# Optimization experiments

Hardware: AMD Instinct MI355X
Metric: run time of the kernel (lower is better)

Reference implementation:

```python
"""Hybrid streaming-encoder trunk: interleaved differential attention / chunkwise retention layers,
each wrapped in a Conformer-style macaron pair of half-step SwiGLU FFNs, with adaLN conditioning.

Inputs:
  x  (BATCH, SEQ, D_MODEL) float32   residual stream
  c  (BATCH, D_MODEL) float32        per-sequence conditioning vector
  plus per-layer parameters (see setup_inputs).
Output:
  (BATCH, SEQ, D_MODEL) float32

Layer i (pre-RMSNorm, adaLN shift/scale/gate from c, plain residual adds):
  x += 1/2 * g1 * SwiGLU_1(mod(norm(x)))
  x += g2 * Mixer_{i mod 2}(mod(norm(x)))     mixer 0 = differential attention + ALiBi,
                                              mixer 1 = multi-scale retention (chunkwise recurrent)
  x += 1/2 * g3 * SwiGLU_2(mod(norm(x)))
followed by one final RMSNorm. All mixers are chunk-causal with CHUNK = 64.
"""
import math
import jax, jax.numpy as jnp
from jax import lax

D_MODEL = 2048
BATCH = 4
SEQ = 4096
DEPTH = 2

CHUNK = 64
Q_BLOCK = 128
N_MIXERS = 2
N_MOD = 9
D_FF = 5632
EPS = 1e-5

DA_HEADS = 8
DA_HEAD_DIM = D_MODEL // (2 * DA_HEADS)
DA_V_DIM = 2 * DA_HEAD_DIM
DA_QKV_WIDTH = 2 * 2 * DA_HEADS * DA_HEAD_DIM + DA_HEADS * DA_V_DIM

RET_HEADS = 8
RET_QK_DIM = D_MODEL // RET_HEADS
RET_V_DIM = 2 * RET_QK_DIM
RET_V_WIDTH = RET_HEADS * RET_V_DIM
RET_PROJ_WIDTH = 2 * RET_HEADS * RET_QK_DIM + 2 * RET_V_WIDTH

N_DA_LAYERS = (DEPTH + 1) // 2
N_RET_LAYERS = DEPTH // 2


F32 = jnp.float32


def rms_norm(x, g):
    xf = x.astype(F32)
    y = xf * lax.rsqrt(jnp.mean(xf * xf, axis=-1, keepdims=True) + EPS)
    return (y * g.astype(F32)).astype(x.dtype)


def head_layer_norm(o, g):
    of = o.astype(F32)
    mu = jnp.mean(of, axis=-1, keepdims=True)
    d = of - mu
    y = d * lax.rsqrt(jnp.mean(d * d, axis=-1, keepdims=True) + EPS)
    return (y * g.astype(F32)).astype(o.dtype)


def modulate(h, shift, scale):
    return h * (1.0 + scale[:, None, :]) + shift[:, None, :]


def swiglu(h, w_in, w_out):
    a, b = jnp.split(h @ w_in, 2, axis=-1)
    return (jax.nn.silu(a) * b) @ w_out


def alibi_slopes(n_heads):
    return jnp.asarray([2.0 ** (-8.0 * (h + 1) / n_heads) for h in range(n_heads)], dtype=F32)


def diff_attention(h, w_qkv, lam, subln_g, w_o, lambda_init):
    """Differential attention with ALiBi and block-causal chunk mask. h (B,S,D)."""
    B, S, _ = h.shape
    H, d = DA_HEADS, DA_HEAD_DIM
    q, k, v = jnp.split(h @ w_qkv, [2 * H * d, 4 * H * d], axis=-1)
    q = q.reshape(B, S, H, 2, d) * (d ** -0.5)
    k = k.reshape(B, S, H, 2, d)
    v = v.reshape(B, S, H, DA_V_DIM)
    lf = lam.astype(F32)
    lam_val = jnp.exp(jnp.sum(lf[0] * lf[1])) - jnp.exp(jnp.sum(lf[2] * lf[3])) + lambda_init
    slopes = alibi_slopes(H)
    pos = jnp.arange(S)
    key_chunk = pos // CHUNK
    nb = S // Q_BLOCK
    qb = q.reshape(B, nb, Q_BLOCK, H, 2, d).transpose(1, 0, 2, 3, 4, 5)

    def block(args):
        q_blk, b_idx = args
        t = b_idx * Q_BLOCK + jnp.arange(Q_BLOCK)
        s = jnp.einsum("bqhnd,bkhnd->bhnqk", q_blk, k).astype(F32)
        dist = jnp.abs(t[:, None] - pos[None, :]).astype(F32)
        s = s - slopes[:, None, None, None] * dist[None, None]
        allowed = key_chunk[None, :] <= (t // CHUNK)[:, None]
        s = jnp.where(allowed, s, -jnp.inf)
        p = jax.nn.softmax(s, axis=-1)
        a = p[:, :, 0] - lam_val * p[:, :, 1]
        return jnp.einsum("bhqk,bkhe->bqhe", a.astype(v.dtype), v)

    o = lax.map(block, (qb, jnp.arange(nb)))
    o = o.transpose(1, 0, 2, 3, 4).reshape(B, S, H, DA_V_DIM)
    o = rms_norm(o, subln_g) * (1.0 - lambda_init)
    return o.reshape(B, S, H * DA_V_DIM) @ w_o


def retention(h, w_qkvg, gn_g, w_o):
    """Multi-scale retention, chunkwise-recurrent form, chunk-causal. h (B,S,D)."""
    B, S, _ = h.shape
    H, dk, dv, C = RET_HEADS, RET_QK_DIM, RET_V_DIM, CHUNK
    nc = S // C
    q, k, v, g = jnp.split(h @ w_qkvg, [H * dk, 2 * H * dk, 2 * H * dk + H * dv], axis=-1)
    q = q.astype(F32).reshape(B, nc, C, H, dk).transpose(1, 0, 3, 2, 4)
    k = (k.astype(F32) * (dk ** -0.5)).reshape(B, nc, C, H, dk).transpose(1, 0, 3, 2, 4)
    v = v.astype(F32).reshape(B, nc, C, H, dv).transpose(1, 0, 3, 2, 4)
    log_gamma = jnp.log(1.0 - 2.0 ** (-5.0 - jnp.arange(H, dtype=F32)))
    idx = jnp.arange(C, dtype=F32)
    inner_decay = jnp.exp(log_gamma[:, None, None] * jnp.abs(idx[:, None] - idx[None, :]))
    q_decay = jnp.exp(log_gamma[:, None] * idx[None, :])[..., None]
    k_decay = jnp.exp(log_gamma[:, None] * (C - idx)[None, :])[..., None]
    chunk_decay = jnp.exp(log_gamma * C)[:, None, None]

    def step(state, inp):
        qc, kc, vc = inp
        inner = jnp.einsum("bhid,bhjd->bhij", qc, kc) * inner_decay
        o = (jnp.einsum("bhij,bhje->bhie", inner, vc)
             + jnp.einsum("bhid,bhde->bhie", qc * q_decay, state))
        state = state * chunk_decay + jnp.einsum("bhjd,bhje->bhde", kc * k_decay, vc)
        return state, o

    state0 = jnp.zeros((B, H, dk, dv), F32)
    _, o = lax.scan(step, state0, (q, k, v))
    o = o.transpose(1, 0, 3, 2, 4).reshape(B, S, H, dv).astype(h.dtype)
    o = head_layer_norm(o, gn_g).reshape(B, S, H * dv)
    return (jax.nn.silu(g) * o) @ w_o


def setup_inputs(seed: int = 0) -> dict:
    key = jax.random.key(seed)
    ks = jax.random.split(key, 20)
    D, F = D_MODEL, D_FF
    nrm = lambda k, shape, s: jax.random.normal(k, shape, F32) * s
    return {
        "x": nrm(ks[0], (BATCH, SEQ, D), 1.0),
        "c": nrm(ks[1], (BATCH, D), 1.0),
        "ada_w": nrm(ks[2], (DEPTH, D, N_MOD * D), 0.5 * D ** -0.5),
        "ada_b": nrm(ks[3], (DEPTH, N_MOD * D), 0.02),
        "norm_g": 1.0 + nrm(ks[4], (DEPTH, 3, D), 0.02),
        "ffn_w_in": nrm(ks[5], (DEPTH, 2, D, 2 * F), D ** -0.5),
        "ffn_w_out": nrm(ks[6], (DEPTH, 2, F, D), F ** -0.5),
        "da_w_qkv": nrm(ks[7], (N_DA_LAYERS, D, DA_QKV_WIDTH), D ** -0.5),
        "da_lambda": nrm(ks[8], (N_DA_LAYERS, 4, DA_HEAD_DIM), 0.1),
        "da_subln_g": 1.0 + nrm(ks[9], (N_DA_LAYERS, DA_V_DIM), 0.02),
        "da_w_o": nrm(ks[10], (N_DA_LAYERS, DA_HEADS * DA_V_DIM, D), (DA_HEADS * DA_V_DIM) ** -0.5),
        "ret_w_qkvg": nrm(ks[11], (N_RET_LAYERS, D, RET_PROJ_WIDTH), D ** -0.5),
        "ret_gn_g": 1.0 + nrm(ks[12], (N_RET_LAYERS, RET_V_DIM), 0.02),
        "ret_w_o": nrm(ks[13], (N_RET_LAYERS, RET_V_WIDTH, D), RET_V_WIDTH ** -0.5),
        "final_g": 1.0 + nrm(ks[14], (D,), 0.02),
    }


def reference(x, c, ada_w, ada_b, norm_g, ffn_w_in, ffn_w_out, da_w_qkv, da_lambda, da_subln_g,
              da_w_o, ret_w_qkvg, ret_gn_g, ret_w_o, final_g):
    cs = jax.nn.silu(c)
    for i in range(DEPTH):
        mod = cs @ ada_w[i] + ada_b[i]
        sh1, sc1, g1, sh2, sc2, g2, sh3, sc3, g3 = jnp.split(mod, N_MOD, axis=-1)
        h = modulate(rms_norm(x, norm_g[i, 0]), sh1, sc1)
        x = x + 0.5 * g1[:, None, :] * swiglu(h, ffn_w_in[i, 0], ffn_w_out[i, 0])
        h = modulate(rms_norm(x, norm_g[i, 1]), sh2, sc2)
        j = i // N_MIXERS
        if i % N_MIXERS == 0:
            lambda_init = 0.8 - 0.6 * math.exp(-0.3 * i)
            y = diff_attention(h, da_w_qkv[j], da_lambda[j], da_subln_g[j], da_w_o[j], lambda_init)
        else:
            y = retention(h, ret_w_qkvg[j], ret_gn_g[j], ret_w_o[j])
        x = x + g2[:, None, :] * y
        h = modulate(rms_norm(x, norm_g[i, 2]), sh3, sc3)
        x = x + 0.5 * g3[:, None, :] * swiglu(h, ffn_w_in[i, 1], ffn_w_out[i, 1])
    return rms_norm(x, final_g)
```

## Files before the change

kernel.hip:

```cpp
#include <hip/hip_runtime.h>
#include <cstdio>
#include <cstdint>
#include <cmath>
namespace pg8 {
#define PG8_LAS __attribute__((address_space(3)))
typedef unsigned short bf16_t;
typedef short bf16x8 __attribute__((ext_vector_type(8)));
typedef float f32x4 __attribute__((ext_vector_type(4)));
typedef unsigned u32x4 __attribute__((ext_vector_type(4)));
constexpr int XS_PANEL = 32 * 16384 + 2048;
constexpr int BM = 256, BK = 64, HALF = 128, HTB = HALF * BK * 2  , STAGE_BYTES = 8 * HTB, NXCD = 8, WGM = 4;

__host__ __device__ __forceinline__ int lds_byte(int r, int c) { const int st = (r >> 4) * 2 + (c >> 5), rr = r & 15, cc = c & 31, ob = rr * 64 + cc * 2; return st * 1024 + (ob ^ (((ob >> 9) & 1) << 5)); }
__host__ __device__ __forceinline__ void stage_rc(int b, int& R, int& C) { const int st = b / 1024, sb = b % 1024, swz = sb ^ (((sb >> 9) & 1) << 5); R = (st >> 1) * 16 + swz / 64; C = (st & 1) * 32 + (swz % 64) / 2; }
__host__ __device__ __forceinline__ int perm32(int rho) { const int n = rho >> 4, i = rho & 15; return 8 * (i >> 2) + 4 * n + (i & 3); }

struct Unit { int pm, pn; };
struct Gemm { const bf16_t* A; const bf16_t* Bt; int M, N, K, lda, ldb, atiled; };

struct StaticOrder {
    int nM, nN, nwg, G, c;
    __host__ __device__ void init(int M, int N, int G_, int c_) { nM = M / BM; nN = N / BM; nwg = nM * nN; G = G_; c = c_; }
    __host__ __device__ bool next(int i, Unit& u) const {
        const long L = (long)i * G + c; if (L >= nwg) return false;
// ... 359 lines not shown
    for (;;) {
        sum = 0u; cnt = 0u; mine = 0u;
#pragma unroll
        for (unsigned j = 0; j < 16; ++j) { const unsigned c = xb_ld(&bar[XB_XCNT(j)]); sum += c; cnt += (c > 0u) ? 1u : 0u; mine = (j == x) ? c : mine; }
        if (sum == G) break;
        __builtin_amdgcn_s_sleep(1);
        if ((++sp & 255u) == 0u) { if (xb_ld(&bar[XB_TMO])) break; if (sp > XB_SPIN_CAP) { atomicAdd(&bar[XB_TMO], 1u); break; } }
    }
    nloc = mine > 0u ? mine : 1u; nx = cnt > 0u ? cnt : 1u;
}

__device__ __forceinline__ void xcd_barrier(const XcdBarrier& b) {
    asm volatile("s_waitcnt vmcnt(0)" ::: "memory");
    __syncthreads();
    if (threadIdx.x == 0) {
        unsigned* bar = b.bar;
        __builtin_amdgcn_s_waitcnt(0);
        unsigned nloc = b.st[0], nx = b.st[1];
        if (nloc == 0u) { xcd_barrier_complete(bar, b.x, nloc, nx); b.st[0] = nloc; b.st[1] = nx; }
        const unsigned old = xb_add(&bar[XB_XSUB(b.x)], 1u);
        const unsigned gen = old / nloc;
        if (old + 1u == (gen + 1u) * nloc) {
            __builtin_amdgcn_fence(__ATOMIC_RELEASE, "agent");
            asm volatile("s_waitcnt vmcnt(0)" ::: "memory");
            const unsigned og = xb_add(&bar[XB_TOP], 1u);
            const unsigned tg = og / nx;
            if (og + 1u == (tg + 1u) * nx) xb_add(&bar[XB_TOPGEN], 1u);
            else XB_SPIN(xb_ld(&bar[XB_TOPGEN]) == tg, bar);
            __builtin_amdgcn_fence(__ATOMIC_ACQUIRE, "agent");
            xb_add(&bar[XB_XGEN(b.x)], 1u);
            asm volatile("s_waitcnt vmcnt(0)" ::: "memory");
        } else {
            XB_SPIN(xb_ld(&bar[XB_XGEN(b.x)]) == gen, bar);
            __builtin_amdgcn_fence(__ATOMIC_ACQUIRE, "agent");
            asm volatile("s_waitcnt vmcnt(0)" ::: "memory");
        }
    }
    __syncthreads();
}


struct Frame {
    LAS unsigned char* lds;
    volatile LAS unsigned* MISC;
    gu32* ctl;
    int tid, lane, wave, G;
};
__device__ __forceinline__ float wave_sum(float v) {
#pragma unroll
    for (int o = 1; o < 64; o <<= 1) v += __shfl_xor(v, o);
    return v;
}

__device__ __forceinline__ void mod_phase(Frame& F, const float* c, const float* ada_w, const float* ada_b, float* mod) {
    LAS float* cs = (LAS float*)F.lds;
    LAS float* red = (LAS float*)(F.lds + 32768);
    for (int i = F.tid; i < NB * DM; i += NWAVES * 64) { const float v = c[i]; cs[i] = v / (1.0f + __expf(-v)); }
    __syncthreads();
    const int cg = F.tid % 36, ks = F.tid / 36;
    for (int cb = blockIdx.x; cb < 256; cb += F.G) {
        const int layer = cb >> 7, col0 = (cb & 127) * 144;
        if (ks < 14) {
            const float* W = ada_w + (size_t)layer * DM * NMOD + col0 + cg * 4;
            f32x4 a0 = {0.f, 0.f, 0.f, 0.f}, a1 = a0, a2 = a0, a3 = a0;
#pragma unroll 4
            for (int k = ks; k < DM; k += 14) {
                const f32x4 w = *(const f32x4*)(W + (size_t)k * NMOD);
                a0 += w * cs[k]; a1 += w * cs[DM + k]; a2 += w * cs[2 * DM + k]; a3 += w * cs[3 * DM + k];
            }
            LAS f32x4* r = (LAS f32x4*)(red + (ks * 4) * 144 + cg * 4);
            r[0] = a0; r[36] = a1; r[72] = a2; r[108] = a3;
        }
        __syncthreads();
        for (int o = F.tid; o < 4 * 144; o += NWAVES * 64) {
            const int b = o / 144, cc = o % 144; float s = 0.f;
#pragma unroll
            for (int k2 = 0; k2 < 14; ++k2) s += red[(k2 * 4 + b) * 144 + cc];
            mod[(size_t)(layer * NB + b) * NMOD + col0 + cc] = s + ada_b[(size_t)layer * NMOD + col0 + cc];
        }
        __syncthreads();
    }
}
__device__ __forceinline__ size_t wt_off(int n, int k, int K) { return (size_t)(n >> 8) * ((size_t)(K >> 6) * 16384 + 2048) + (size_t)(k >> 6) * 16384 + (size_t)(n & 255) * 64 + (k & 63); }
__device__ __forceinline__ void transpose_item(const float* W, int K, int N, bf16* WT, int ldk, int mode, LAS float* scr, int item, int lane) {
    const int nblk = N / 32, kb = item / nblk, nb = item % nblk, k0 = 64 * kb, n0 = 32 * nb;
#pragma unroll 8
    for (int i = 0; i < 32; ++i) { const int kk = 2 * i + (lane >> 5); scr[kk * 33 + (lane & 31)] = W[(size_t)(k0 + kk) * N + n0 + (lane & 31)]; }
    LDS_WAIT(); asm volatile("" ::: "memory");
    int r0 = n0;
    if (mode == 1) { const int up = n0 >= FF ? 1 : 0, j = n0 - up * FF; r0 = (j >> 7) * 256 + up * 128 + (j & 127); }
    const int c = lane & 7;
#pragma unroll
    for (int j = 0; j < 4; ++j) { const int n = (lane >> 3) + 8 * j; const LAS float* s = scr + (8 * c) * 33 + n;
        v4u o; o.x = pk2(s[0 * 33], s[1 * 33]); o.y = pk2(s[2 * 33], s[3 * 33]); o.z = pk2(s[4 * 33], s[5 * 33]); o.w = pk2(s[6 * 33], s[7 * 33]);
        *(GAS v4u*)(WT + wt_off(r0 + n, k0 + 8 * c, K)) = o; }
    LDS_WAIT(); asm volatile("" ::: "memory");
}
struct WPtrs { const float *w_in, *w_out, *w_qkv, *w_oda, *w_qkvg, *w_oret; unsigned char* ws; };
__device__ __forceinline__ void convert_phase(Frame& F, const WPtrs& P) {
    LAS float* scr = (LAS float*)(F.lds + F.wave * 16384);
    const int gw = blockIdx.x * NWAVES + F.wave, NGW = F.G * NWAVES;
    constexpr int I_IN = (DM / 64) * (FF2 / 32), I_OUT = (FF / 64) * (DM / 32), I_QKV = (DM / 64) * (NQKV / 32), I_ODA = (DM / 64) * (DM / 32), I_QKVG = (DM / 64) * (NPROJ / 32), I_ORET = (RVW / 64) * (DM / 32);
    constexpr int NITEMS = 4 * I_IN + 4 * I_OUT + I_QKV + I_ODA + I_QKVG + I_ORET;
    for (int it = gw; it < NITEMS; it += NGW) {
        int r = it;
        if (r < 4 * I_IN) { const int f = r / I_IN; transpose_item(P.w_in + (size_t)f * DM * FF2, DM, FF2, (bf16*)(P.ws + WS_WIN + f * WIN_BYTES), LDH, 1, scr, r % I_IN, F.lane); continue; } r -= 4 * I_IN;
        if (r < 4 * I_OUT) { const int f = r / I_OUT; transpose_item(P.w_out + (size_t)f * FF * DM, FF, DM, (bf16*)(P.ws + WS_WOUT + f * WOUT_BYTES), LDF, 0, scr, r % I_OUT, F.lane); continue; } r -= 4 * I_OUT;
        if (r < I_QKV) { transpose_item(P.w_qkv, DM, NQKV, (bf16*)(P.ws + WS_WQKV), LDH, 0, scr, r, F.lane); continue; } r -= I_QKV;
        if (r < I_ODA) { transpose_item(P.w_oda, DM, DM, (bf16*)(P.ws + WS_WODA), LDH, 0, scr, r, F.lane); continue; } r -= I_ODA;
        if (r < I_QKVG) { transpose_item(P.w_qkvg, DM, NPROJ, (bf16*)(P.ws + WS_WQKVG), LDH, 0, scr, r, F.lane); continue; } r -= I_QKVG;
        transpose_item(P.w_oret, RVW, DM, (bf16*)(P.ws + WS_WORET), LDR, 0, scr, r, F.lane);
    }
}
constexpr int BIASP = 12288;
__device__ __forceinline__ void pre_phase(Frame& F, const float* A_x_in, const float* A_norm_g, const float* A_mod, unsigned char* A_ws) {
    float* gsm = (float*)(A_ws + WS_GSM); float* bias = (float*)(A_ws + WS_BIAS); float* ssq = (float*)(A_ws + WS_SSQ); bf16* Hb = (bf16*)(A_ws + WS_H);
    const int gw = blockIdx.x * NWAVES + F.wave, NGW = F.G * NWAVES;
    for (int i = blockIdx.x * (NWAVES * 64) + F.tid; i < 6 * NB * DM; i += F.G * NWAVES * 64) {
        const int s = i / (NB * DM), b = (i / DM) % NB, col = i % DM, layer = s / 3, j = s % 3;
        gsm[i] = A_norm_g[(size_t)s * DM + col] * (1.0f + A_mod[(size_t)(layer * NB + b) * NMOD + (3 * j + 1) * DM + col]);
    }
    for (int m = gw; m < M; m += NGW) {
        const int b = m >> 12;
        const f32x4* sc4 = (const f32x4*)(A_mod + (size_t)b * NMOD + DM); const f32x4* g4 = (const f32x4*)A_norm_g;
        const f32x4* xr = (const f32x4*)(A_x_in + (size_t)m * DM);
        f32x4 v[8]; float ss = 0.f;
#pragma unroll
        for (int j = 0; j < 8; ++j) { v[j] = xr[F.lane + 64 * j]; ss += (v[j].x * v[j].x + v[j].y * v[j].y) + (v[j].z * v[j].z + v[j].w * v[j].w); }
        ss = wave_sum(ss);
        if (F.lane == 0) ssq[m] = ss;
        bf16* o = Hb + (size_t)(m >> 8) * pg8::XS_PANEL + (size_t)(m & 255) * 64;
#pragma unroll
        for (int j = 0; j < 8; ++j) { const int c4 = F.lane + 64 * j, col = 4 * c4; const f32x4 y = v[j] * (g4[c4] * (sc4[c4] + 1.0f));
            v2u w; w.x = pk2(y.x, y.y); w.y = pk2(y.z, y.w); *(v2u*)(o + (size_t)(col >> 6) * 16384 + (col & 63)) = w; }
    }
    for (int s = 0; s < 6; ++s) {
        const int layer = s / 3, j = s % 3;
        const bf16* Wt; int N;
        if (s == 1) { Wt = (const bf16*)(A_ws + WS_WQKV); N = NQKV; } else if (s == 4) { Wt = (const bf16*)(A_ws + WS_WQKVG); N = NPROJ; }
        else { const int f = (s == 0) ? 0 : (s == 2) ? 1 : (s == 3) ? 2 : 3; Wt = (const bf16*)(A_ws + WS_WIN + (size_t)f * WIN_BYTES); N = FF2; }
        float sh[4][32];
#pragma unroll
        for (int b = 0; b < 4; ++b)
#pragma unroll
            for (int jj = 0; jj < 4; ++jj) { const float* sp = A_mod + (size_t)(layer * NB + b) * NMOD + (3 * j) * DM + 8 * F.lane + 512 * jj;
                const f32x4 a = *(const f32x4*)sp, c = *(const f32x4*)(sp + 4);
                sh[b][8 * jj + 0] = a.x; sh[b][8 * jj + 1] = a.y; sh[b][8 * jj + 2] = a.z; sh[b][8 * jj + 3] = a.w; sh[b][8 * jj + 4] = c.x; sh[b][8 * jj + 5] = c.y; sh[b][8 * jj + 6] = c.z; sh[b][8 * jj + 7] = c.w; }
        for (int n = gw; n < N; n += NGW) {
            const bf16* wr = Wt + wt_off(n, 8 * (F.lane & 7), DM) + (size_t)(F.lane >> 3) * 16384;
            float a0 = 0.f, a1 = 0.f, a2 = 0.f, a3 = 0.f;
#pragma unroll
            for (int jj = 0; jj < 4; ++jj) { const v4u wv = *(const v4u*)(wr + (size_t)(8 * jj) * 16384);
                const float w0 = bflo(wv.x), w1 = bfhi(wv.x), w2 = bflo(wv.y), w3 = bfhi(wv.y), w4 = bflo(wv.z), w5 = bfhi(wv.z), w6 = bflo(wv.w), w7 = bfhi(wv.w);
#define PRE_DOT(acc, b) acc += w0 * sh[b][8 * jj] + w1 * sh[b][8 * jj + 1] + w2 * sh[b][8 * jj + 2] + w3 * sh[b][8 * jj + 3] + w4 * sh[b][8 * jj + 4] + w5 * sh[b][8 * jj + 5] + w6 * sh[b][8 * jj + 6] + w7 * sh[b][8 * jj + 7]
                PRE_DOT(a0, 0); PRE_DOT(a1, 1); PRE_DOT(a2, 2); PRE_DOT(a3, 3);
#undef PRE_DOT
            }
            a0 = wave_sum(a0); a1 = wave_sum(a1); a2 = wave_sum(a2); a3 = wave_sum(a3);
            if (F.lane == 0) { float* bo = bias + (size_t)(s * NB) * BIASP + n; bo[0] = a0; bo[BIASP] = a1; bo[2 * BIASP] = a2; bo[3 * BIASP] = a3; }
        }
    }
}
__device__ __forceinline__ void ssq_reduce(Frame& F, const float* part, float* ssq) {
    for (int row = blockIdx.x * (NWAVES * 64) + F.tid; row < M; row += F.G * NWAVES * 64) { float s = 0.f;
#pragma unroll
        for (int k = 0; k < 32; ++k) s += part[(size_t)k * M + row];
        ssq[row] = s; }
}
__device__ __forceinline__ void ssq_pair(Frame& F, const float* part, float* ssq, int pa, int pb) {
    const int pm = (F.tid < 256) ? pa : pb;
    if (pm >= 0) { const int row = pm * 256 + (F.tid & 255); float s = 0.f;
#pragma unroll
        for (int k = 0; k < 32; ++k) s += part[(size_t)k * M + row];
        ssq[row] = s; }
}
template <class Sched> __device__ __forceinline__ void ssq_local(Frame& F, const Sched& S, const float* part, float* ssq) {
    int p0 = -1, p1 = -1; pg8::Unit u;
    for (int i = 0; S.next(i, u); ++i) {
        if (u.pm == p0 || u.pm == p1) continue;
        if (p0 < 0) p0 = u.pm; else if (p1 < 0) p1 = u.pm; else { ssq_pair(F, part, ssq, p0, p1); p0 = u.pm; p1 = -1; }
    }
    ssq_pair(F, part, ssq, p0, p1);
    asm volatile("s_waitcnt vmcnt(0)" ::: "memory");
    __syncthreads();
}
__device__ __forceinline__ void final_phase(Frame& F, const unsigned short* xh, float* out, const float* g) {
    const int gw = blockIdx.x * NWAVES + F.wave, NGW = F.G * NWAVES;
    for (int m = gw; m < M; m += NGW) {
        const unsigned short* xr = xh + (size_t)(m >> 8) * 8 * 65536 + (size_t)(m & 255) * 256 + 4 * F.lane;
        f32x4 v[8]; float ss = 0.f;
#pragma unroll
        for (int j = 0; j < 8; ++j) { const v2u h = *(const v2u*)(xr + (size_t)j * 65536); const pg8::f32x2 a = pg8::unpk_f16(h.x), c = pg8::unpk_f16(h.y);
            v[j] = (f32x4){a.x, a.y, c.x, c.y}; ss += (v[j].x * v[j].x + v[j].y * v[j].y) + (v[j].z * v[j].z + v[j].w * v[j].w); }
        const float rstd = 1.0f / sqrtf(wave_sum(ss) * (1.0f / DM) + EPS);
        f32x4* orow = (f32x4*)(out + (size_t)m * DM); const f32x4* g4 = (const f32x4*)g;
#pragma unroll
        for (int j = 0; j < 8; ++j) orow[F.lane + 64 * j] = (v[j] * rstd) * g4[F.lane + 64 * j];
    }
}

constexpr size_t WS_KMAX = 65536;
__device__ __forceinline__ void att_kmax_phase(Frame& F, const bf16* qkv, unsigned* kmax) {
    const int gw = blockIdx.x * NWAVES + F.wave, NGW = F.G * NWAVES;
    for (int r8 = gw; r8 < M / 8; r8 += NGW) {
        float mx = 0.f;
        for (int j = 0; j < 8; ++j) { const v4u* kp = (const v4u*)(qkv + (size_t)(8 + (F.lane >> 3)) * PJT + (size_t)(r8 * 8 + j) * 256 + 32 * (F.lane & 7)); float ss = 0.f;
#pragma unroll
            for (int u = 0; u < 4; ++u) { const v4u kk = kp[u];
                ss += bflo(kk.x) * bflo(kk.x) + bfhi(kk.x) * bfhi(kk.x) + bflo(kk.y) * bflo(kk.y) + bfhi(kk.y) * bfhi(kk.y) + bflo(kk.z) * bflo(kk.z) + bfhi(kk.z) * bfhi(kk.z) + bflo(kk.w) * bflo(kk.w) + bfhi(kk.w) * bfhi(kk.w); }
            ss += __shfl_xor(ss, 1); ss += __shfl_xor(ss, 2); mx = fmaxf(mx, ss); }
        if ((F.lane & 3) == 0) atomicMax(kmax + ((r8 * 8) >> 12) * 16 + (F.lane >> 2), __float_as_uint(mx));
    }
}
namespace attp {
typedef short bf16x8 __attribute__((ext_vector_type(8)));
typedef short s16x4 __attribute__((ext_vector_type(4)));
typedef float f32x16 __attribute__((ext_vector_type(16)));
constexpr int KTILE = 2 * 32 * 256;
constexpr int VSTR = 1088, VTILE = 16 * VSTR;
constexpr int PSTREAM = 2 * 1024 + 256 + 16;
constexpr int K_OFF = 0, V_OFF = 3 * KTILE, P_OFF = V_OFF + 4 * VTILE, LQ_OFF = P_OFF + 2 * 4 * PSTREAM, SUBG_OFF = LQ_OFF + 4 * 32 * 4, MARG_OFF = SUBG_OFF + 1024, END_OFF = MARG_OFF + 16;
static_assert(END_OFF <= MISC_OFF && 2 * 128 * 64 * 4 <= P_OFF, "attention LDS map");
__device__ __forceinline__ s16x4 vtr(const LAS char* p) { return __builtin_bit_cast(s16x4, __builtin_amdgcn_ds_read_tr16_b64_v4i16((LAS s16x4*)p)); }
__device__ __forceinline__ float hmax(float v) { auto rr = __builtin_amdgcn_permlane32_swap(__float_as_uint(v), __float_as_uint(v), false, false); return fmaxf(__uint_as_float(rr[0]), __uint_as_float(rr[1])); }
__device__ __forceinline__ float hsum(float v) { auto rr = __builtin_amdgcn_permlane32_swap(__float_as_uint(v), __float_as_uint(v), false, false); return __uint_as_float(rr[0]) + __uint_as_float(rr[1]); }
__device__ __forceinline__ bf16x8 pack8(const f32x16& p, int s) {
    v4u w; w.x = pg8::cvt_pk_bf16(p[8 * s + 0], p[8 * s + 1]); w.y = pg8::cvt_pk_bf16(p[8 * s + 2], p[8 * s + 3]); w.z = pg8::cvt_pk_bf16(p[8 * s + 4], p[8 * s + 5]); w.w = pg8::cvt_pk_bf16(p[8 * s + 6], p[8 * s + 7]);
    return __builtin_bit_cast(bf16x8, w);
}
}
__device__ __forceinline__ void att_pc_phase(Frame& F, const bf16* qkv, bf16* ao, const float* lam, const float* subg, const float* kmax) {
    using namespace attp;
    __builtin_amdgcn_s_waitcnt(0x0F70);
    LAS char* L = (LAS char*)F.lds;
    const int lane = F.lane, r = lane & 31, hh = lane >> 5, w = F.wave;
    const bool producer = w < 4; const int st = w & 3, map = st >> 1, rg = st & 1;
    if (w == 0) {
        const float s1 = wave_sum(lam[lane] * lam[128 + lane] + lam[64 + lane] * lam[192 + lane]);
        const float s2 = wave_sum(lam[256 + lane] * lam[384 + lane] + lam[320 + lane] * lam[448 + lane]);
        if (lane == 0) F.MISC[16] = __float_as_uint(expf(s1) - expf(s2) + LAMBDA_INIT0);
    }
    if (F.tid < 256) ((LAS float*)(L + SUBG_OFF))[F.tid] = subg[F.tid] * (1.0f - LAMBDA_INIT0);
    __syncthreads();
// ... 236 lines not shown
            }
            RET_BAR1();
            asm volatile("s_waitcnt vmcnt(5)" : "+v"(qr[0]), "+v"(qr[1]), "+v"(qr[2]), "+v"(qr[3]) :: "memory");
#pragma unroll
            for (int i = 0; i < 4; ++i) *(LAS v4u*)(L + QB_OFF + (4 * w + i) * TS + lane * 16) = qr[i];
            const int n2 = n + 2 < 64 ? n + 2 : 63;
            if (w >= 4) {
                { const unsigned va_ = (unsigned)(uintptr_t)(L + vb_off + vtr_l + eb * 64), pa_ = (unsigned)(uintptr_t)(L + pr_l + ib * 128);
                  asm volatile("s_nop 4\n\tds_read_b64_tr_b16 v[200:201], %[v] offset:0\n\tds_read_b64_tr_b16 v[202:203], %[v] offset:4352\n\tds_read_b128 v[204:207], %[p] offset:0\n\tds_read_b64_tr_b16 v[208:209], %[v] offset:256\n\tds_read_b64_tr_b16 v[210:211], %[v] offset:4608\n\tds_read_b128 v[212:215], %[p] offset:32\n\tds_read_b64_tr_b16 v[216:217], %[v] offset:512\n\tds_read_b64_tr_b16 v[218:219], %[v] offset:4864\n\tds_read_b128 v[220:223], %[p] offset:64\n\tds_read_b64_tr_b16 v[224:225], %[v] offset:768\n\tds_read_b64_tr_b16 v[226:227], %[v] offset:5120\n\tds_read_b128 v[228:231], %[p] offset:96\n\ts_waitcnt lgkmcnt(9)\n\tv_mfma_f32_32x32x16_bf16 %[t], v[200:203], v[204:207], %[t]\n\ts_waitcnt lgkmcnt(6)\n\tv_mfma_f32_32x32x16_bf16 %[t], v[208:211], v[212:215], %[t]\n\ts_waitcnt lgkmcnt(3)\n\tv_mfma_f32_32x32x16_bf16 %[t], v[216:219], v[220:223], %[t]\n\ts_waitcnt lgkmcnt(0)\n\tv_mfma_f32_32x32x16_bf16 %[t], v[224:227], v[228:231], %[t]\n\ts_nop 15" : [t] "+v"(t) : [v] "v"(va_), [p] "v"(pa_) : "memory", "v200", "v201", "v202", "v203", "v204", "v205", "v206", "v207", "v208", "v209", "v210", "v211", "v212", "v213", "v214", "v215", "v216", "v217", "v218", "v219", "v220", "v221", "v222", "v223", "v224", "v225", "v226", "v227", "v228", "v229", "v230", "v231"); }
                const int osoff = ((rowbase + 64 * n) * LDR + h * 512 + sl * 64 + 32 * eb) * 2;
#pragma unroll
                for (int g = 0; g < 4; ++g) { v2u wv; wv.x = pk2(t[4 * g + 0], t[4 * g + 1]); wv.y = pk2(t[4 * g + 2], t[4 * g + 3]);
                    bstore8(sd_ro, wv, ovoff, osoff + 16 * g); }
            }
#pragma unroll
            for (int ks = 0; ks < 4; ++ks) qr[ks] = bload16(sd_proj, lo_qk, qtile_b + (n2 * 64 + 4 * w + ks) * 512);
            { const unsigned ka_ = (unsigned)(uintptr_t)(L + kb_off + ktr_l), va_ = (unsigned)(uintptr_t)(L + vb_off + vtr_l);
              asm volatile("s_nop 4\n\tds_read_b64_tr_b16 v[200:201], %[k] offset:0\n\tds_read_b64_tr_b16 v[202:203], %[k] offset:4160\n\tds_read_b64_tr_b16 v[204:205], %[v] offset:0\n\tds_read_b64_tr_b16 v[206:207], %[v] offset:4352\n\tds_read_b64_tr_b16 v[208:209], %[v] offset:64\n\tds_read_b64_tr_b16 v[210:211], %[v] offset:4416\n\tds_read_b64_tr_b16 v[212:213], %[k] offset:16640\n\tds_read_b64_tr_b16 v[214:215], %[k] offset:20800\n\tds_read_b64_tr_b16 v[216:217], %[v] offset:256\n\tds_read_b64_tr_b16 v[218:219], %[v] offset:4608\n\tds_read_b64_tr_b16 v[220:221], %[v] offset:320\n\tds_read_b64_tr_b16 v[222:223], %[v] offset:4672\n\ts_waitcnt lgkmcnt(6)\n\tv_mfma_f32_32x32x16_bf16 %[c0], v[204:207], v[200:203], %[c0]\n\tv_mfma_f32_32x32x16_bf16 %[c1], v[208:211], v[200:203], %[c1]\n\tds_read_b64_tr_b16 v[224:225], %[k] offset:512\n\tds_read_b64_tr_b16 v[226:227], %[k] offset:4672\n\tds_read_b64_tr_b16 v[228:229], %[v] offset:512\n\tds_read_b64_tr_b16 v[230:231], %[v] offset:4864\n\tds_read_b64_tr_b16 v[232:233], %[v] offset:576\n\tds_read_b64_tr_b16 v[234:235], %[v] offset:4928\n\ts_waitcnt lgkmcnt(6)\n\tv_mfma_f32_32x32x16_bf16 %[c0], v[216:219], v[212:215], %[c0]\n\tv_mfma_f32_32x32x16_bf16 %[c1], v[220:223], v[212:215], %[c1]\n\tds_read_b64_tr_b16 v[200:201], %[k] offset:17152\n\tds_read_b64_tr_b16 v[202:203], %[k] offset:21312\n\tds_read_b64_tr_b16 v[204:205], %[v] offset:768\n\tds_read_b64_tr_b16 v[206:207], %[v] offset:5120\n\tds_read_b64_tr_b16 v[208:209], %[v] offset:832\n\tds_read_b64_tr_b16 v[210:211], %[v] offset:5184\n\ts_waitcnt lgkmcnt(6)\n\tv_mfma_f32_32x32x16_bf16 %[c0], v[228:231], v[224:227], %[c0]\n\tv_mfma_f32_32x32x16_bf16 %[c1], v[232:235], v[224:227], %[c1]\n\ts_waitcnt lgkmcnt(0)\n\tv_mfma_f32_32x32x16_bf16 %[c0], v[204:207], v[200:203], %[c0]\n\tv_mfma_f32_32x32x16_bf16 %[c1], v[208:211], v[200:203], %[c1]\n\ts_nop 15" : [c0] "+v"(acc[0]), [c1] "+v"(acc[1]) : [k] "v"(ka_), [v] "v"(va_) : "memory", "v200", "v201", "v202", "v203", "v204", "v205", "v206", "v207", "v208", "v209", "v210", "v211", "v212", "v213", "v214", "v215", "v216", "v217", "v218", "v219", "v220", "v221", "v222", "v223", "v224", "v225", "v226", "v227", "v228", "v229", "v230", "v231", "v232", "v233", "v234", "v235"); }
            RET_ST_WRITE();
        }
#undef RET_ST_WRITE
#undef RET_ISSUE_V
#undef RET_ISSUE_QK
#undef RET_QLOAD
#undef RET_ISSUE_PIECE
    }
    RET_BAR0();
}

__device__ __forceinline__ void retfin_phase(Frame& F, const bf16* ro, const bf16* proj, const float* gn, bf16* rg) {
    const int gw = blockIdx.x * NWAVES + F.wave, NGW = F.G * NWAVES;
    const f32x4 g0 = *(const f32x4*)(gn + F.lane * 8), g1 = *(const f32x4*)(gn + F.lane * 8 + 4);
    for (int m = gw; m < M; m += NGW) {
        v4u ov[8], gv[8];
#pragma unroll
        for (int h = 0; h < 8; ++h) { ov[h] = *(const v4u*)(ro + (size_t)m * LDR + h * 512 + F.lane * 8); gv[h] = *(const v4u*)(proj + (size_t)(32 + 2 * h + (F.lane >> 5)) * PJT + (size_t)m * 256 + (F.lane & 31) * 8); }
#pragma unroll
        for (int h = 0; h < 8; ++h) {
            float x[8] = {bflo(ov[h].x), bfhi(ov[h].x), bflo(ov[h].y), bfhi(ov[h].y), bflo(ov[h].z), bfhi(ov[h].z), bflo(ov[h].w), bfhi(ov[h].w)};
            const float gt[8] = {bflo(gv[h].x), bfhi(gv[h].x), bflo(gv[h].y), bfhi(gv[h].y), bflo(gv[h].z), bfhi(gv[h].z), bflo(gv[h].w), bfhi(gv[h].w)};
            float s = 0.f;
#pragma unroll
            for (int k = 0; k < 8; ++k) s += x[k];
            const float mu = wave_sum(s) * (1.0f / 512.0f); float q = 0.f;
#pragma unroll
            for (int k = 0; k < 8; ++k) { x[k] -= mu; q += x[k] * x[k]; }
            const float rstd = 1.0f / sqrtf(wave_sum(q) * (1.0f / 512.0f) + EPS);
            v4u w; w.x = pk2(x[0] * rstd * g0.x * gt[0], x[1] * rstd * g0.y * gt[1]); w.y = pk2(x[2] * rstd * g0.z * gt[2], x[3] * rstd * g0.w * gt[3]);
            w.z = pk2(x[4] * rstd * g1.x * gt[4], x[5] * rstd * g1.y * gt[5]); w.w = pk2(x[6] * rstd * g1.z * gt[6], x[7] * rstd * g1.w * gt[7]);
            *(v4u*)(rg + (size_t)m * LDR + h * 512 + F.lane * 8) = w;
        }
    }
}

constexpr int NPH = 18;
struct Args { const float* in[15]; float* out; unsigned char* ws; int ph_lo, ph_hi; };
static_assert(sizeof(Args) == 17 * 8 + 8, "Args has no padding");
__global__ void __launch_bounds__(NWAVES * 64, 2) mk_fwd(Args args) {
    extern __shared__ __attribute__((aligned(16))) unsigned char lds[];
    Frame F;
    F.lds = (LAS unsigned char*)lds;
    F.MISC = (volatile LAS unsigned*)(F.lds + MISC_OFF);
    F.tid = threadIdx.x; F.lane = F.tid & 63; F.wave = __builtin_amdgcn_readfirstlane(F.tid >> 6);
    F.G = gridDim.x;
    unsigned char* ws = args.ws;
    F.ctl = (gu32*)(ws + WS_CTL);
    if (F.tid < 64) F.MISC[F.tid] = 0u;
    __syncthreads();
    XcdBarrier bar; bar.bar = (unsigned*)(F.ctl + CW_BAR); bar.x = 0; bar.st = nullptr;
    if (MK_ONE_LAUNCH) bar = xcd_barrier_post((unsigned*)(F.ctl + CW_BAR), F.MISC + 8);
    const int lo = args.ph_lo, hi = args.ph_hi;
#define IN(k) (lo <= (k) && (k) < hi)
#define SEAM(k) do { if (IN(k) && IN((k) + 1)) xcd_barrier(bar); } while (0)
    const float* x_in = args.in[0]; const float* c_in = args.in[1]; const float* ada_w = args.in[2]; const float* ada_b = args.in[3]; const float* norm_g = args.in[4];
    const float* da_lambda = args.in[8]; const float* da_subln = args.in[9]; const float* ret_gn = args.in[12]; const float* final_g = args.in[14];
    float* xres = args.out;
    unsigned short* XH = (unsigned short*)(ws + WS_XH);
    float* mod = (float*)(ws + WS_MOD);
    bf16* Hb = (bf16*)(ws + WS_H); bf16* BIG = (bf16*)(ws + WS_BIG); bf16* AO = (bf16*)(ws + WS_AO); bf16* RO = (bf16*)(ws + WS_RO);
    LAS unsigned char* glds = F.lds + RING_OFF;

    if (IN(0)) {
        mod_phase(F, c_in, ada_w, ada_b, mod);
        WPtrs P{args.in[5], args.in[6], args.in[7], args.in[10], args.in[11], args.in[13], ws};
        convert_phase(F, P);
    }
    SEAM(0);
    if (IN(1)) pre_phase(F, x_in, norm_g, mod, ws);
    SEAM(1);
    float* gsm = (float*)(ws + WS_GSM); float* biasv = (float*)(ws + WS_BIAS); float* ssq = (float*)(ws + WS_SSQ);
    float* PART = (float*)(ws + WS_AO - 2 * MiB);
#define GATE_OF(s) (mod + (size_t)((s) / 3) * NB * NMOD + (3 * ((s) % 3) + 2) * DM)
#define FFN_BLOCK(PH, f, s, XIN, NEXT, SN, FIRST) \
    if (IN(PH)) { pg8::Gemm g{Hb, (const bf16*)(ws + WS_WIN + (f) * WIN_BYTES), M, FF2, DM, LDH, LDH, 1}; pg8::StaticOrder S; S.init(M, FF2, F.G, (int)blockIdx.x); if ((s) != 0) ssq_local(F, S, PART, ssq + (size_t)(s) * M); \
        pg8::EpiSwiglu E{BIG, LDF, ssq + (size_t)(s) * M, biasv + (size_t)(s) * NB * BIASP, BIASP}; pg8::gemm_phase<pg8::EpiSwiglu, pg8::StaticOrder, PG8_ALIGN, PG8_SP2>(glds, g, S, E); } \
    SEAM(PH); \
    if (IN((PH) + 1)) { pg8::Gemm g{BIG, (const bf16*)(ws + WS_WOUT + (f) * WOUT_BYTES), M, DM, FF, LDF, LDF, 1}; pg8::StaticOrder S; S.init(M, DM, F.G, (int)blockIdx.x); \
        pg8::EpiResid<NEXT, FIRST> E{(XIN), XH, GATE_OF(s), Hb, gsm + (size_t)(SN) * NB * DM, PART, NMOD, LDH, 0.5f, 0}; \
        pg8::gemm_phase<pg8::EpiResid<NEXT, FIRST>, pg8::StaticOrder, PG8_ALIGN, PG8_SP2>(glds, g, S, E); } \
    SEAM((PH) + 1);

    FFN_BLOCK(2, 0, 0, x_in, true, 1, true)
    if (IN(4)) { pg8::Gemm g{Hb, (const bf16*)(ws + WS_WQKV), M, NQKV, DM, LDH, LDH, 1}; pg8::StaticOrder S; S.init(M, NQKV, F.G, (int)blockIdx.x); ssq_local(F, S, PART, ssq + (size_t)1 * M);
        pg8::EpiProj<0> E{BIG, LDQ, QSCALE, ssq + (size_t)1 * M, biasv + (size_t)1 * NB * BIASP, BIASP}; pg8::gemm_phase<pg8::EpiProj<0>, pg8::StaticOrder, PG8_ALIGN, PG8_SP2>(glds, g, S, E); }
    SEAM(4);
    if (IN(5)) { att_kmax_phase(F, BIG, (unsigned*)(ws + WS_KMAX)); xcd_barrier(bar); att_pc_phase(F, BIG, AO, da_lambda, da_subln, (const float*)(ws + WS_KMAX)); }
    SEAM(5);
    if (IN(6)) { pg8::Gemm g{AO, (const bf16*)(ws + WS_WODA), M, DM, DM, LDH, LDH, 0}; pg8::StaticOrder S; S.init(M, DM, F.G, (int)blockIdx.x);
        pg8::EpiResid<true, false> E{XH, XH, GATE_OF(1), Hb, gsm + (size_t)2 * NB * DM, PART, NMOD, LDH, 1.0f, 0};
        pg8::gemm_phase<pg8::EpiResid<true, false>, pg8::StaticOrder, PG8_ALIGN, PG8_SP2>(glds, g, S, E); }
    SEAM(6);
    FFN_BLOCK(7, 1, 2, XH, true, 3, false)
    FFN_BLOCK(9, 2, 3, XH, true, 4, false)
    if (IN(11)) { pg8::Gemm g{Hb, (const bf16*)(ws + WS_WQKVG), M, NPROJ, DM, LDH, LDH, 1}; pg8::StaticOrder S; S.init(M, NPROJ, F.G, (int)blockIdx.x); ssq_local(F, S, PART, ssq + (size_t)4 * M);
        pg8::EpiProj<1> E{BIG, LDP, 1.0f, ssq + (size_t)4 * M, biasv + (size_t)4 * NB * BIASP, BIASP}; pg8::gemm_phase<pg8::EpiProj<1>, pg8::StaticOrder, PG8_ALIGN, PG8_SP2>(glds, g, S, E); }
    SEAM(11);
    if (IN(12)) ret_phase(F, BIG, RO);
    SEAM(12);
    if (IN(13)) retfin_phase(F, RO, BIG, ret_gn, AO);
    SEAM(13);
    if (IN(14)) { pg8::Gemm g{AO, (const bf16*)(ws + WS_WORET), M, DM, RVW, LDR, LDR, 0}; pg8::StaticOrder S; S.init(M, DM, F.G, (int)blockIdx.x);
        pg8::EpiResid<true, false> E{XH, XH, GATE_OF(4), Hb, gsm + (size_t)5 * NB * DM, PART, NMOD, LDH, 1.0f, 0};
        pg8::gemm_phase<pg8::EpiResid<true, false>, pg8::StaticOrder, PG8_ALIGN, PG8_SP2>(glds, g, S, E); }
    SEAM(14);
    FFN_BLOCK(15, 3, 5, XH, false, 0, false)
    if (IN(17)) final_phase(F, XH, xres, final_g);
#undef IN
#undef SEAM
#undef GATE_OF
#undef FFN_BLOCK
}

extern "C" void kernel_launch(void* const* d_in, const int* in_sizes, int n_in, void* d_out, int out_size, void* d_ws, size_t ws_size, hipStream_t stream) {
    static int grid = 0;
    if (grid == 0) {
        if (n_in != 15 || in_sizes[0] != M * DM || out_size != M * DM || ws_size < WS_END) { fprintf(stderr, "kernel_launch: unexpected shapes: n_in %d in0 %d out %d ws %zu (need %zu)\n", n_in, n_in > 0 ? in_sizes[0] : -1, out_size, ws_size, (size_t)WS_END); grid = -1; return; }
        int dev = 0, cus = 0, per_cu = 0;
        if (hipGetDevice(&dev) != hipSuccess || hipDeviceGetAttribute(&cus, hipDeviceAttributeMultiprocessorCount, dev) != hipSuccess) { fprintf(stderr, "kernel_launch: device query failed\n"); grid = -1; return; }
        if (hipFuncSetAttribute((const void*)mk_fwd, hipFuncAttributeMaxDynamicSharedMemorySize, LDS_BYTES) != hipSuccess) { fprintf(stderr, "kernel_launch: hipFuncSetAttribute failed\n"); grid = -1; return; }
        if (hipOccupancyMaxActiveBlocksPerMultiprocessor(&per_cu, (const void*)mk_fwd, NWAVES * 64, LDS_BYTES) != hipSuccess || per_cu < 1) fprintf(stderr, "kernel_launch: note: occupancy query reports %d workgroups per CU\n", per_cu);
        (void)hipGetLastError();
        grid = cus;
    }
    if (grid < 0) return;
    if (hipMemsetAsync((char*)d_ws + WS_CTL, 0, CTL_ZERO_BYTES, stream) != hipSuccess) { fprintf(stderr, "kernel_launch: memset failed\n"); return; }
    Args a{};
    for (int i = 0; i < 15; ++i) a.in[i] = (const float*)d_in[i];
    a.out = (float*)d_out; a.ws = (unsigned char*)d_ws;
#if MK_ONE_LAUNCH
    a.ph_lo = 0; a.ph_hi = NPH;
    hipLaunchKernelGGL(mk_fwd, dim3(grid), dim3(NWAVES * 64), LDS_BYTES, stream, a);
#else
    for (int p = 0; p < NPH; ++p) { a.ph_lo = p; a.ph_hi = p + 1; hipLaunchKernelGGL(mk_fwd, dim3(grid), dim3(NWAVES * 64), LDS_BYTES, stream, a); }
#endif
    const hipError_t le = hipPeekAtLastError();
    if (le != hipSuccess) fprintf(stderr, "kernel_launch: launch failed: %s\n", hipGetErrorName(le));
}
```

Before: 6.373 ms.

## Fuse shift-bias dot products into weight conversion with per-k-block partials

Moves the per-layer shift·W bias computation out of the pre-phase and into the weight transpose/convert pass. Each transpose item now forms partial dot products of its converted bf16 weights with the adaLN shift vectors. The partials go to a scratch region, and the pre-phase reduces them over the 32 k-blocks. This avoids re-reading the converted weights from global memory in the pre-phase, but it adds a grid barrier between mod_phase and convert_phase, plus extra shuffles and scratch writes.

After: 6.368 ms. Within noise of the previous version (-0.1%).

```diff
diff --git a/kernel.hip b/kernel.hip
--- a/kernel.hip
+++ b/kernel.hip
@@ -465,7 +465,8 @@
     }
 }
 __device__ __forceinline__ size_t wt_off(int n, int k, int K) { return (size_t)(n >> 8) * ((size_t)(K >> 6) * 16384 + 2048) + (size_t)(k >> 6) * 16384 + (size_t)(n & 255) * 64 + (k & 63); }
-__device__ __forceinline__ void transpose_item(const float* W, int K, int N, bf16* WT, int ldk, int mode, LAS float* scr, int item, int lane) {
+constexpr int BIASP = 12288;
+__device__ __forceinline__ void transpose_item(const float* W, int K, int N, bf16* WT, int ldk, int mode, LAS float* scr, int item, int lane, const float* shp, float* part) {
     const int nblk = N / 32, kb = item / nblk, nb = item % nblk, k0 = 64 * kb, n0 = 32 * nb;
 #pragma unroll 8
     for (int i = 0; i < 32; ++i) { const int kk = 2 * i + (lane >> 5); scr[kk * 33 + (lane & 31)] = W[(size_t)(k0 + kk) * N + n0 + (lane & 31)]; }
@@ -473,13 +474,26 @@
     int r0 = n0;
     if (mode == 1) { const int up = n0 >= FF ? 1 : 0, j = n0 - up * FF; r0 = (j >> 7) * 256 + up * 128 + (j & 127); }
     const int c = lane & 7;
+    f32x4 sa[4], sb[4];
+    if (shp) {
+#pragma unroll
+        for (int b = 0; b < 4; ++b) { const float* q = shp + (size_t)b * NMOD + k0 + 8 * c; sa[b] = *(const f32x4*)q; sb[b] = *(const f32x4*)(q + 4); } }
 #pragma unroll
     for (int j = 0; j < 4; ++j) { const int n = (lane >> 3) + 8 * j; const LAS float* s = scr + (8 * c) * 33 + n;
         v4u o; o.x = pk2(s[0 * 33], s[1 * 33]); o.y = pk2(s[2 * 33], s[3 * 33]); o.z = pk2(s[4 * 33], s[5 * 33]); o.w = pk2(s[6 * 33], s[7 * 33]);
-        *(GAS v4u*)(WT + wt_off(r0 + n, k0 + 8 * c, K)) = o; }
+        *(GAS v4u*)(WT + wt_off(r0 + n, k0 + 8 * c, K)) = o;
+        if (shp) {
+            const float w0 = bflo(o.x), w1 = bfhi(o.x), w2 = bflo(o.y), w3 = bfhi(o.y), w4 = bflo(o.z), w5 = bfhi(o.z), w6 = bflo(o.w), w7 = bfhi(o.w);
+#pragma unroll
+            for (int b = 0; b < 4; ++b) {
+                float d = ((w0 * sa[b].x + w1 * sa[b].y) + (w2 * sa[b].z + w3 * sa[b].w)) + ((w4 * sb[b].x + w5 * sb[b].y) + (w6 * sb[b].z + w7 * sb[b].w));
+                d += __shfl_xor(d, 1); d += __shfl_xor(d, 2); d += __shfl_xor(d, 4);
+                if (c == 0) part[(size_t)(kb * 4 + b) * BIASP + r0 + n] = d; }
+        } }
     LDS_WAIT(); asm volatile("" ::: "memory");
 }
-struct WPtrs { const float *w_in, *w_out, *w_qkv, *w_oda, *w_qkvg, *w_oret; unsigned char* ws; };
+struct WPtrs { const float *w_in, *w_out, *w_qkv, *w_oda, *w_qkvg, *w_oret; unsigned char* ws; const float* mod; float* part; };
+constexpr size_t PARTS = (size_t)32 * 4 * BIASP;
 __device__ __forceinline__ void convert_phase(Frame& F, const WPtrs& P) {
     LAS float* scr = (LAS float*)(F.lds + F.wave * 16384);
     const int gw = blockIdx.x * NWAVES + F.wave, NGW = F.G * NWAVES;
@@ -487,15 +501,15 @@
     constexpr int NITEMS = 4 * I_IN + 4 * I_OUT + I_QKV + I_ODA + I_QKVG + I_ORET;
     for (int it = gw; it < NITEMS; it += NGW) {
         int r = it;
-        if (r < 4 * I_IN) { const int f = r / I_IN; transpose_item(P.w_in + (size_t)f * DM * FF2, DM, FF2, (bf16*)(P.ws + WS_WIN + f * WIN_BYTES), LDH, 1, scr, r % I_IN, F.lane); continue; } r -= 4 * I_IN;
-        if (r < 4 * I_OUT) { const int f = r / I_OUT; transpose_item(P.w_out + (size_t)f * FF * DM, FF, DM, (bf16*)(P.ws + WS_WOUT + f * WOUT_BYTES), LDF, 0, scr, r % I_OUT, F.lane); continue; } r -= 4 * I_OUT;
-        if (r < I_QKV) { transpose_item(P.w_qkv, DM, NQKV, (bf16*)(P.ws + WS_WQKV), LDH, 0, scr, r, F.lane); continue; } r -= I_QKV;
-        if (r < I_ODA) { transpose_item(P.w_oda, DM, DM, (bf16*)(P.ws + WS_WODA), LDH, 0, scr, r, F.lane); continue; } r -= I_ODA;
-        if (r < I_QKVG) { transpose_item(P.w_qkvg, DM, NPROJ, (bf16*)(P.ws + WS_WQKVG), LDH, 0, scr, r, F.lane); continue; } r -= I_QKVG;
-        transpose_item(P.w_oret, RVW, DM, (bf16*)(P.ws + WS_WORET), LDR, 0, scr, r, F.lane);
-    }
-}
-constexpr int BIASP = 12288;
+        if (r < 4 * I_IN) { const int f = r / I_IN, sl_ = (f == 0) ? 0 : (f == 1) ? 2 : (f == 2) ? 3 : 5;
+            transpose_item(P.w_in + (size_t)f * DM * FF2, DM, FF2, (bf16*)(P.ws + WS_WIN + f * WIN_BYTES), LDH, 1, scr, r % I_IN, F.lane, P.mod + (size_t)((sl_ / 3) * NB) * NMOD + (3 * (sl_ % 3)) * DM, P.part + sl_ * PARTS); continue; } r -= 4 * I_IN;
+        if (r < 4 * I_OUT) { const int f = r / I_OUT; transpose_item(P.w_out + (size_t)f * FF * DM, FF, DM, (bf16*)(P.ws + WS_WOUT + f * WOUT_BYTES), LDF, 0, scr, r % I_OUT, F.lane, nullptr, nullptr); continue; } r -= 4 * I_OUT;
+        if (r < I_QKV) { transpose_item(P.w_qkv, DM, NQKV, (bf16*)(P.ws + WS_WQKV), LDH, 0, scr, r, F.lane, P.mod + (size_t)(0 * NB) * NMOD + 3 * DM, P.part + 1 * PARTS); continue; } r -= I_QKV;
+        if (r < I_ODA) { transpose_item(P.w_oda, DM, DM, (bf16*)(P.ws + WS_WODA), LDH, 0, scr, r, F.lane, nullptr, nullptr); continue; } r -= I_ODA;
+        if (r < I_QKVG) { transpose_item(P.w_qkvg, DM, NPROJ, (bf16*)(P.ws + WS_WQKVG), LDH, 0, scr, r, F.lane, P.mod + (size_t)(1 * NB) * NMOD + 3 * DM, P.part + 4 * PARTS); continue; } r -= I_QKVG;
+        transpose_item(P.w_oret, RVW, DM, (bf16*)(P.ws + WS_WORET), LDR, 0, scr, r, F.lane, nullptr, nullptr);
+    }
+}
 __device__ __forceinline__ void pre_phase(Frame& F, const float* A_x_in, const float* A_norm_g, const float* A_mod, unsigned char* A_ws) {
     float* gsm = (float*)(A_ws + WS_GSM); float* bias = (float*)(A_ws + WS_BIAS); float* ssq = (float*)(A_ws + WS_SSQ); bf16* Hb = (bf16*)(A_ws + WS_H);
     const int gw = blockIdx.x * NWAVES + F.wave, NGW = F.G * NWAVES;
@@ -517,31 +531,13 @@
         for (int j = 0; j < 8; ++j) { const int c4 = F.lane + 64 * j, col = 4 * c4; const f32x4 y = v[j] * (g4[c4] * (sc4[c4] + 1.0f));
             v2u w; w.x = pk2(y.x, y.y); w.y = pk2(y.z, y.w); *(v2u*)(o + (size_t)(col >> 6) * 16384 + (col & 63)) = w; }
     }
-    for (int s = 0; s < 6; ++s) {
-        const int layer = s / 3, j = s % 3;
-        const bf16* Wt; int N;
-        if (s == 1) { Wt = (const bf16*)(A_ws + WS_WQKV); N = NQKV; } else if (s == 4) { Wt = (const bf16*)(A_ws + WS_WQKVG); N = NPROJ; }
-        else { const int f = (s == 0) ? 0 : (s == 2) ? 1 : (s == 3) ? 2 : 3; Wt = (const bf16*)(A_ws + WS_WIN + (size_t)f * WIN_BYTES); N = FF2; }
-        float sh[4][32];
-#pragma unroll
-        for (int b = 0; b < 4; ++b)
-#pragma unroll
-            for (int jj = 0; jj < 4; ++jj) { const float* sp = A_mod + (size_t)(layer * NB + b) * NMOD + (3 * j) * DM + 8 * F.lane + 512 * jj;
-                const f32x4 a = *(const f32x4*)sp, c = *(const f32x4*)(sp + 4);
-                sh[b][8 * jj + 0] = a.x; sh[b][8 * jj + 1] = a.y; sh[b][8 * jj + 2] = a.z; sh[b][8 * jj + 3] = a.w; sh[b][8 * jj + 4] = c.x; sh[b][8 * jj + 5] = c.y; sh[b][8 * jj + 6] = c.z; sh[b][8 * jj + 7] = c.w; }
-        for (int n = gw; n < N; n += NGW) {
-            const bf16* wr = Wt + wt_off(n, 8 * (F.lane & 7), DM) + (size_t)(F.lane >> 3) * 16384;
-            float a0 = 0.f, a1 = 0.f, a2 = 0.f, a3 = 0.f;
-#pragma unroll
-            for (int jj = 0; jj < 4; ++jj) { const v4u wv = *(const v4u*)(wr + (size_t)(8 * jj) * 16384);
-                const float w0 = bflo(wv.x), w1 = bfhi(wv.x), w2 = bflo(wv.y), w3 = bfhi(wv.y), w4 = bflo(wv.z), w5 = bfhi(wv.z), w6 = bflo(wv.w), w7 = bfhi(wv.w);
-#define PRE_DOT(acc, b) acc += w0 * sh[b][8 * jj] + w1 * sh[b][8 * jj + 1] + w2 * sh[b][8 * jj + 2] + w3 * sh[b][8 * jj + 3] + w4 * sh[b][8 * jj + 4] + w5 * sh[b][8 * jj + 5] + w6 * sh[b][8 * jj + 6] + w7 * sh[b][8 * jj + 7]
-                PRE_DOT(a0, 0); PRE_DOT(a1, 1); PRE_DOT(a2, 2); PRE_DOT(a3, 3);
-#undef PRE_DOT
-            }
-            a0 = wave_sum(a0); a1 = wave_sum(a1); a2 = wave_sum(a2); a3 = wave_sum(a3);
-            if (F.lane == 0) { float* bo = bias + (size_t)(s * NB) * BIASP + n; bo[0] = a0; bo[BIASP] = a1; bo[2 * BIASP] = a2; bo[3 * BIASP] = a3; }
-        }
+    const float* part = (const float*)(A_ws + WS_BIG);
+    for (int i = blockIdx.x * (NWAVES * 64) + F.tid; i < 6 * NB * BIASP; i += F.G * NWAVES * 64) {
+        const int n = i % BIASP, sb_ = i / BIASP, s = sb_ >> 2, b = sb_ & 3, N = (s == 1) ? NQKV : (s == 4) ? NPROJ : FF2;
+        if (n < N) { const float* pp = part + (size_t)s * PARTS + (size_t)b * BIASP + n; float a = 0.f;
+#pragma unroll 8
+            for (int kb = 0; kb < 32; ++kb) a += pp[(size_t)kb * 4 * BIASP];
+            bias[i] = a; }
     }
 }
 __device__ __forceinline__ void ssq_reduce(Frame& F, const float* part, float* ssq) {
@@ -944,7 +940,8 @@
 
     if (IN(0)) {
         mod_phase(F, c_in, ada_w, ada_b, mod);
-        WPtrs P{args.in[5], args.in[6], args.in[7], args.in[10], args.in[11], args.in[13], ws};
+        xcd_barrier(bar);
+        WPtrs P{args.in[5], args.in[6], args.in[7], args.in[10], args.in[11], args.in[13], ws, mod, (float*)(ws + WS_BIG)};
         convert_phase(F, P);
     }
     SEAM(0);
```
